# Kernel optimization log

Hardware: AMD Instinct MI355X
Metric: run time of the kernel (lower is better)

## Reference

```python
import jax, jax.numpy as jnp
from jax import lax
import numpy as np

D_MODEL = 1024
BATCH = 2
SEQ = 8192
DEPTH = 1
DEC_BATCH = 128
DEC_SEQ = 4

MIX_W = D_MODEL
M_WIDTH = MIX_W // 2
M_HEADS = 4
M_DV = M_WIDTH // M_HEADS
M_DK = M_DV // 2
QK_W = 2 * M_HEADS * M_DK
CONV_W = 4
CHUNK = 128
A_WIDTH = MIX_W - M_WIDTH
A_HEADS = 8
A_HD = A_WIDTH // A_HEADS
A_KV = 2
A_GROUP = A_HEADS // A_KV
KV_W = A_KV * A_HD
WINDOW = 128
D_FF = 4 * D_MODEL
P_DIM = 256
PROJ_W = QK_W + 2 * M_WIDTH + 2 * M_HEADS + A_WIDTH + 2 * KV_W
EPS = 1e-6


F32 = jnp.float32


def rms_norm(x, g):
    xf = x.astype(F32)
    y = xf * lax.rsqrt(jnp.mean(xf * xf, axis=-1, keepdims=True) + EPS)
    return (y * g.astype(F32)).astype(x.dtype)


def split_projection(z):
    sizes = (QK_W, M_WIDTH, M_WIDTH, 2 * M_HEADS, A_WIDTH, KV_W, KV_W)
    cuts = [int(c) for c in np.cumsum(sizes)[:-1]]
    return jnp.split(z, cuts, axis=-1)


def short_conv(u, buf, w):
    T = u.shape[1]
    up = jnp.concatenate([buf.astype(u.dtype), u], axis=1)
    out = sum(w[j] * up[:, j:j + T] for j in range(CONV_W))
    return jax.nn.silu(out), up[:, T:]


def mlstm_heads(qk, v, gates, b_gates):
    B, T, _ = qk.shape
    q, k = jnp.split(qk, 2, axis=-1)
    q = q.reshape(B, T, M_HEADS, M_DK).transpose(0, 2, 1, 3).astype(F32) * (M_DK ** -0.5)
    k = k.reshape(B, T, M_HEADS, M_DK).transpose(0, 2, 1, 3).astype(F32)
    v = v.reshape(B, T, M_HEADS, M_DV).transpose(0, 2, 1, 3).astype(F32)
    g = gates.astype(F32) + b_gates.astype(F32)
    ig = g[..., :M_HEADS].transpose(0, 2, 1)
    lf = jax.nn.log_sigmoid(g[..., M_HEADS:]).transpose(0, 2, 1)
    return q, k, v, ig, lf


def mlstm_chunk(state, blk):
    c_prev, n_prev, m_prev = state
    q, k, v, ig, lf = blk
    L = q.shape[2]
    b = jnp.cumsum(lf, axis=-1)
    causal = jnp.tril(jnp.ones((L, L), dtype=bool))
    log_d = jnp.where(causal, b[..., :, None] - b[..., None, :] + ig[..., None, :], -jnp.inf)
    log_inter = b + m_prev[..., None]
    m_t = jnp.maximum(log_inter, jnp.max(log_d, axis=-1))
    w_intra = jnp.exp(log_d - m_t[..., None])
    w_inter = jnp.exp(log_inter - m_t)
    s = jnp.einsum('bhtd,bhsd->bhts', q, k) * w_intra
    num = jnp.einsum('bhts,bhsv->bhtv', s, v) + w_inter[..., None] * jnp.einsum('bhtd,bhdv->bhtv', q, c_prev)
    den = jnp.sum(s, axis=-1) + w_inter * jnp.einsum('bhtd,bhd->bht', q, n_prev)
    h = num / jnp.maximum(jnp.abs(den), jnp.exp(-m_t))[..., None]
    b_last = b[..., -1]
    log_w = b_last[..., None] - b + ig
    m_new = jnp.maximum(b_last + m_prev, jnp.max(log_w, axis=-1))
    w_k = jnp.exp(log_w - m_new[..., None])
    decay = jnp.exp(b_last + m_prev - m_new)
    c_new = decay[..., None, None] * c_prev + jnp.einsum('bhs,bhsd,bhsv->bhdv', w_k, k, v)
    n_new = decay[..., None] * n_prev + jnp.einsum('bhs,bhsd->bhd', w_k, k)
    return (c_new, n_new, m_new), h


def mlstm_prompt(q, k, v, ig, lf):
    B, H, T, _ = q.shape
    nc = T // CHUNK

    def to_chunks(a):
        return jnp.moveaxis(a.reshape((B, H, nc, CHUNK) + a.shape[3:]), 2, 0)

    init = (jnp.zeros((B, H, M_DK, M_DV), F32), jnp.zeros((B, H, M_DK), F32), jnp.zeros((B, H), F32))
    final, h = lax.scan(mlstm_chunk, init, tuple(to_chunks(a) for a in (q, k, v, ig, lf)))
    h = jnp.moveaxis(h, 0, 2).reshape(B, H, T, M_DV)
    return final, h


def mlstm_output(h, o, g):
    B, H, T, _ = h.shape
    hn = h * lax.rsqrt(jnp.mean(h * h, axis=-1, keepdims=True) + EPS)
    hn = hn * g.astype(F32).reshape(M_HEADS, 1, M_DV)
    hn = hn.transpose(0, 2, 1, 3).reshape(B, T, M_WIDTH)
    return (jax.nn.sigmoid(o.astype(F32)) * hn).astype(o.dtype)


def alibi_slopes():
    return jnp.exp2(-8.0 * jnp.arange(1, A_HEADS + 1, dtype=F32) / A_HEADS).reshape(A_KV, A_GROUP)


def sink_softmax(scores, sinks):
    s = sinks.astype(F32).reshape(A_KV, A_GROUP)[:, :, None, None]
    m = jnp.maximum(jnp.max(scores, axis=-1, keepdims=True), s)
    e = jnp.exp(scores - m)
    return e / (jnp.sum(e, axis=-1, keepdims=True) + jnp.exp(s - m))


def swa_prompt(q, k, v, sinks):
    B, T = q.shape[:2]
    nb = T // WINDOW
    qb = q.reshape(B, nb, WINDOW, A_KV, A_GROUP, A_HD).astype(F32)
    kb = k.reshape(B, nb, WINDOW, A_KV, A_HD).astype(F32)
    vb = v.reshape(B, nb, WINDOW, A_KV, A_HD).astype(F32)
    pad = ((0, 0), (1, 0), (0, 0), (0, 0), (0, 0))
    kk = jnp.concatenate([jnp.pad(kb, pad)[:, :-1], kb], axis=2)
    vv = jnp.concatenate([jnp.pad(vb, pad)[:, :-1], vb], axis=2)
    qi = jnp.arange(WINDOW)[:, None] + WINDOW
    si = jnp.arange(2 * WINDOW)[None, :]
    d = qi - si
    band = (d >= 0) & (d <= WINDOW)
    not_first = jnp.arange(nb)[:, None, None] > 0
    valid = band[None] & (not_first | (si >= WINDOW)[None])
    scores = jnp.einsum('bnqkgd,bnskd->bnkgqs', qb, kk) * (A_HD ** -0.5)
    scores = scores - alibi_slopes()[:, :, None, None] * d.astype(F32)
    scores = jnp.where(valid[None, :, None, None], scores, -jnp.inf)
    p = sink_softmax(scores, sinks)
    out = jnp.einsum('bnkgqs,bnskd->bnqkgd', p, vv)
    return out.reshape(B, T, A_WIDTH)


def swa_sample(q, k, v, k_buf, v_buf, sinks):
    B, T = q.shape[:2]
    k_all = jnp.concatenate([k_buf.astype(k.dtype), k], axis=1)
    v_all = jnp.concatenate([v_buf.astype(v.dtype), v], axis=1)
    qi = jnp.arange(T)[:, None] + WINDOW
    si = jnp.arange(WINDOW + T)[None, :]
    d = qi - si
    valid = (d >= 0) & (d <= WINDOW)
    qh = q.reshape(B, T, A_KV, A_GROUP, A_HD).astype(F32)
    scores = jnp.einsum('bqkgd,bskd->bkgqs', qh, k_all.astype(F32)) * (A_HD ** -0.5)
    scores = scores - alibi_slopes()[:, :, None, None] * d.astype(F32)
    scores = jnp.where(valid, scores, -jnp.inf)
    p = sink_softmax(scores, sinks)
    out = jnp.einsum('bkgqs,bskd->bqkgd', p, v_all.astype(F32)).reshape(B, T, A_WIDTH)
    return out, k_all[:, T:], v_all[:, T:]


def decoder_layer(x, p, lp, state):
    B, T, _ = x.shape
    xn = rms_norm(x, lp['norm_mix_pre'])
    qk_raw, v_m, o_m, gates, q_a, k_a, v_a = split_projection(xn @ lp['w_in'])
    q_a = q_a.reshape(B, T, A_HEADS, A_HD)
    k_a = k_a.reshape(B, T, A_KV, A_HD)
    v_a = v_a.reshape(B, T, A_KV, A_HD)
    if state is None:
        conv_buf = jnp.zeros((B, CONV_W - 1, QK_W), x.dtype)
    else:
        c0, n0, m0, conv_buf, k_buf, v_buf = state
    qk, conv_new = short_conv(qk_raw, conv_buf, lp['conv_w'])
    q, k, v, ig, lf = mlstm_heads(qk, v_m, gates, lp['b_gates'])
    if state is None:
        (c_new, n_new, m_new), h = mlstm_prompt(q, k, v, ig, lf)
        att = swa_prompt(q_a, k_a, v_a, lp['attn_sinks'])
        k_new, v_new = k_a[:, -WINDOW:], v_a[:, -WINDOW:]
    else:
        init = (c0.astype(F32), n0.astype(F32), m0.astype(F32))
        (c_new, n_new, m_new), h = mlstm_chunk(init, (q, k, v, ig, lf))
        att, k_new, v_new = swa_sample(q_a, k_a, v_a, k_buf, v_buf, lp['attn_sinks'])
    y_m = mlstm_output(h, o_m, lp['mlstm_norm'])
    y_a = rms_norm(att.astype(x.dtype), lp['attn_norm'])
    mix = jnp.concatenate([y_m, y_a], axis=-1) @ lp['w_out']
    x = x + rms_norm(mix, lp['norm_mix_post'])
    u = rms_norm(x, lp['norm_ffn_pre'])
    f = jnp.square(jax.nn.relu(u @ lp['w_up'])) @ lp['w_down']
    x = x + rms_norm(f, lp['norm_ffn_post'])
    x = x + jax.nn.sigmoid(x @ lp['w_pgate']) * (p @ lp['w_pproj'])
    return x, (c_new, n_new, m_new, conv_new, k_new, v_new)


def setup_inputs(seed: int = 0) -> dict:
    key = jax.random.key(seed)
    ks = jax.random.split(key, 26)

    def nrm(k, shape, s):
        return jax.random.normal(k, shape, F32) * s

    def gain(k, width):
        return 1.0 + 0.1 * jax.random.normal(k, (DEPTH, width), F32)

    b_i = nrm(ks[0], (DEPTH, M_HEADS), 0.1)
    b_f = 3.0 + nrm(ks[1], (DEPTH, M_HEADS), 0.5)
    return {
        'x_prompt': nrm(ks[2], (BATCH, SEQ, D_MODEL), 1.0),
        'x_sample': nrm(ks[3], (DEC_BATCH, DEC_SEQ, D_MODEL), 1.0),
        'p_prompt': nrm(ks[4], (DEPTH, BATCH, SEQ, P_DIM), 1.0),
        'p_sample': nrm(ks[5], (DEPTH, DEC_BATCH, DEC_SEQ, P_DIM), 1.0),
        'state_mlstm_c': nrm(ks[6], (DEPTH, DEC_BATCH, M_HEADS, M_DK, M_DV), 0.5),
        'state_mlstm_n': nrm(ks[7], (DEPTH, DEC_BATCH, M_HEADS, M_DK), 1.0),
        'state_mlstm_m': nrm(ks[8], (DEPTH, DEC_BATCH, M_HEADS), 1.0),
        'state_mlstm_conv': nrm(ks[9], (DEPTH, DEC_BATCH, CONV_W - 1, QK_W), 1.0),
        'cache_swa_k': nrm(ks[10], (DEPTH, DEC_BATCH, WINDOW, A_KV, A_HD), 1.0),
        'cache_swa_v': nrm(ks[11], (DEPTH, DEC_BATCH, WINDOW, A_KV, A_HD), 1.0),
        'norm_mix_pre': gain(ks[12], D_MODEL),
        'w_in': nrm(ks[13], (DEPTH, D_MODEL, PROJ_W), D_MODEL ** -0.5),
        'b_gates': jnp.concatenate([b_i, b_f], axis=-1),
        'conv_w': nrm(ks[14], (DEPTH, CONV_W, QK_W), CONV_W ** -0.5),
        'mlstm_norm': gain(ks[15], M_WIDTH),
        'attn_sinks': nrm(ks[16], (DEPTH, A_HEADS), 1.0),
        'attn_norm': gain(ks[17], A_WIDTH),
        'w_out': nrm(ks[18], (DEPTH, MIX_W, D_MODEL), MIX_W ** -0.5),
        'norm_mix_post': gain(ks[19], D_MODEL),
        'norm_ffn_pre': gain(ks[20], D_MODEL),
        'w_up': nrm(ks[21], (DEPTH, D_MODEL, D_FF), D_MODEL ** -0.5),
        'w_down': nrm(ks[22], (DEPTH, D_FF, D_MODEL), D_FF ** -0.5),
        'norm_ffn_post': gain(ks[23], D_MODEL),
        'w_pgate': nrm(ks[24], (DEPTH, D_MODEL, D_MODEL), D_MODEL ** -0.5),
        'w_pproj': nrm(ks[25], (DEPTH, P_DIM, D_MODEL), P_DIM ** -0.5),
    }


def reference(x_prompt, x_sample, p_prompt, p_sample, state_mlstm_c, state_mlstm_n, state_mlstm_m,
              state_mlstm_conv, cache_swa_k, cache_swa_v, norm_mix_pre, w_in, b_gates, conv_w,
              mlstm_norm, attn_sinks, attn_norm, w_out, norm_mix_post, norm_ffn_pre, w_up, w_down,
              norm_ffn_post, w_pgate, w_pproj):
    hp, hs = x_prompt, x_sample
    new_p = [[] for _ in range(6)]
    new_s = [[] for _ in range(6)]
    for i in range(DEPTH):
        lp = {
            'norm_mix_pre': norm_mix_pre[i], 'w_in': w_in[i], 'b_gates': b_gates[i],
            'conv_w': conv_w[i], 'mlstm_norm': mlstm_norm[i], 'attn_sinks': attn_sinks[i],
            'attn_norm': attn_norm[i], 'w_out': w_out[i], 'norm_mix_post': norm_mix_post[i],
            'norm_ffn_pre': norm_ffn_pre[i], 'w_up': w_up[i], 'w_down': w_down[i],
            'norm_ffn_post': norm_ffn_post[i], 'w_pgate': w_pgate[i], 'w_pproj': w_pproj[i],
        }
        hp, sp = decoder_layer(hp, p_prompt[i], lp, None)
        st = (state_mlstm_c[i], state_mlstm_n[i], state_mlstm_m[i], state_mlstm_conv[i],
              cache_swa_k[i], cache_swa_v[i])
        hs, ss = decoder_layer(hs, p_sample[i], lp, st)
        for lst, a in zip(new_p, sp):
            lst.append(a)
# ... rest of the reference not shown
```

## Files before the change

kernel.hip:

```cpp
#include <hip/hip_runtime.h>
#include <hip/hip_cooperative_groups.h>
#include <cstdio>
#include <cstdint>
namespace cg = cooperative_groups;
namespace pg8 {
#define PG8_LAS __attribute__((address_space(3)))
typedef unsigned short bf16_t;
typedef short bf16x8 __attribute__((ext_vector_type(8)));
typedef float f32x4 __attribute__((ext_vector_type(4)));
typedef unsigned u32x4 __attribute__((ext_vector_type(4)));
constexpr int BM = 256, BK = 64, HALF = 128, HTB = HALF * BK * 2  , STAGE_BYTES = 8 * HTB, NXCD = 8, WGM = 8;

__host__ __device__ __forceinline__ int lds_byte(int r, int c) { const int st = (r >> 4) * 2 + (c >> 5), rr = r & 15, cc = c & 31, ob = rr * 64 + cc * 2; return st * 1024 + (ob ^ (((ob >> 9) & 1) << 5)); }
__host__ __device__ __forceinline__ void stage_rc(int b, int& R, int& C) { const int st = b / 1024, sb = b % 1024, swz = sb ^ (((sb >> 9) & 1) << 5); R = (st >> 1) * 16 + swz / 64; C = (st & 1) * 32 + (swz % 64) / 2; }
__host__ __device__ __forceinline__ int perm32(int rho) { const int n = rho >> 4, i = rho & 15; return 8 * (i >> 2) + 4 * n + (i & 3); }

struct Unit { int pm, pn; };
struct Gemm { const bf16_t* A; const bf16_t* Bt; int M, N, K; };

struct StaticOrder {
    int nM, nN, nwg, G, c;
    __host__ __device__ void init(int M, int N, int G_, int c_) { nM = M / BM; nN = N / BM; nwg = nM * nN; G = G_; c = c_; }
    __host__ __device__ bool next(int i, Unit& u) const {
        const long L = (long)i * G + c; if (L >= nwg) return false;
// ... 646 lines not shown
#pragma unroll
        for (int rg = 0; rg < 4; ++rg) { const int v = vt * 32 + 8 * rg + 4 * hi;
            u32x2 o; o.x = pk2(acc[vt][4 * rg] * rn * g4[rg][0], acc[vt][4 * rg + 1] * rn * g4[rg][1]); o.y = pk2(acc[vt][4 * rg + 2] * rn * g4[rg][2], acc[vt][4 * rg + 3] * rn * g4[rg][3]);
            *(LAS u32x2*)(STG + l32 * 136 + v) = o; } }
    LDS_WAIT(); asm volatile("" ::: "memory");
#pragma unroll
    for (int i = 0; i < 8; ++i) { const int rr = 4 * i + (lane >> 4), ch = lane & 15; const u32x4 hw = *(const LAS u32x4*)(STG + rr * 136 + ch * 8); const u32x4 ow = ogr[i];
        u32x4 y;
#pragma unroll
        for (int e = 0; e < 4; ++e) y[e] = pk2(sigmoidf_(bflo(ow[e])) * bflo(hw[e]), sigmoidf_(bfhi(ow[e])) * bfhi(hw[e]));
        *(u32x4*)(YMIX + (size_t)(row0 + tb * 32 + rr) * DM + h * 128 + ch * 8) = y; }
    __syncthreads();
}
#define XB_TMO      128
#define XB_XCNT(j)  (256  + 64 * (j))
#define XB_XSUB(j)  (1280 + 64 * (j))
#define XB_XGEN(j)  (2304 + 64 * (j))
#define XB_TOP      3328
#define XB_TOPGEN   3392
#define XCD_BAR_WORDS 3456
#define XB_SPIN_CAP (1u << 18)

__device__ __forceinline__ unsigned xb_ld(unsigned* p)              { return __hip_atomic_load(p, __ATOMIC_RELAXED, __HIP_MEMORY_SCOPE_AGENT); }
__device__ __forceinline__ unsigned xb_add(unsigned* p, unsigned v) { return __hip_atomic_fetch_add(p, v, __ATOMIC_RELAXED, __HIP_MEMORY_SCOPE_AGENT); }
__device__ __forceinline__ unsigned xb_xcc_id() { return (unsigned)__builtin_amdgcn_s_getreg((3 << 11) | 20) & 0xFu; }
#define XB_SPIN(cond, bar) do { unsigned _sp = 0; while (cond) { __builtin_amdgcn_s_sleep(1); \
    if ((++_sp & 255u) == 0u) { if (xb_ld(&(bar)[XB_TMO])) break; if (_sp > XB_SPIN_CAP) { atomicAdd(&(bar)[XB_TMO], 1u); break; } } } } while (0)

struct XcdBarrier {
    unsigned* bar; unsigned x;
    volatile LAS unsigned* st;
};

__device__ __forceinline__ XcdBarrier xcd_barrier_post(unsigned* bar, volatile LAS unsigned* st) {
    XcdBarrier b; b.bar = bar; b.x = xb_xcc_id(); b.st = st;
    if (threadIdx.x == 0) (void)xb_add(&bar[XB_XCNT(b.x)], 1u);
    return b;
}
__device__ __forceinline__ void xcd_barrier_complete(unsigned* bar, unsigned x, unsigned& nloc, unsigned& nx) {
    const unsigned G = gridDim.x * gridDim.y * gridDim.z;
    unsigned sum, cnt, mine, sp = 0u;
    for (;;) {
        sum = 0u; cnt = 0u; mine = 0u;
#pragma unroll
        for (unsigned j = 0; j < 16; ++j) { const unsigned c = xb_ld(&bar[XB_XCNT(j)]); sum += c; cnt += (c > 0u) ? 1u : 0u; mine = (j == x) ? c : mine; }
        if (sum == G) break;
        __builtin_amdgcn_s_sleep(1);
        if ((++sp & 255u) == 0u) { if (xb_ld(&bar[XB_TMO])) break; if (sp > XB_SPIN_CAP) { atomicAdd(&bar[XB_TMO], 1u); break; } }
    }
    nloc = mine > 0u ? mine : 1u; nx = cnt > 0u ? cnt : 1u;
}

__device__ __forceinline__ void xcd_barrier(const XcdBarrier& b) {
    asm volatile("s_waitcnt vmcnt(0)" ::: "memory");
    __syncthreads();
    if (threadIdx.x == 0) {
        unsigned* bar = b.bar;
        __builtin_amdgcn_s_waitcnt(0);
        unsigned nloc = b.st[0], nx = b.st[1];
        if (nloc == 0u) { xcd_barrier_complete(bar, b.x, nloc, nx); b.st[0] = nloc; b.st[1] = nx; }
        const unsigned old = xb_add(&bar[XB_XSUB(b.x)], 1u);
        const unsigned gen = old / nloc;
        if (old + 1u == (gen + 1u) * nloc) {
            __builtin_amdgcn_fence(__ATOMIC_RELEASE, "agent");
            asm volatile("s_waitcnt vmcnt(0)" ::: "memory");
            const unsigned og = xb_add(&bar[XB_TOP], 1u);
            const unsigned tg = og / nx;
            if (og + 1u == (tg + 1u) * nx) xb_add(&bar[XB_TOPGEN], 1u);
            else XB_SPIN(xb_ld(&bar[XB_TOPGEN]) == tg, bar);
            __builtin_amdgcn_fence(__ATOMIC_ACQUIRE, "agent");
            xb_add(&bar[XB_XGEN(b.x)], 1u);
            asm volatile("s_waitcnt vmcnt(0)" ::: "memory");
        } else {
            XB_SPIN(xb_ld(&bar[XB_XGEN(b.x)]) == gen, bar);
            __builtin_amdgcn_fence(__ATOMIC_ACQUIRE, "agent");
            asm volatile("s_waitcnt vmcnt(0)" ::: "memory");
        }
    }
    __syncthreads();
}
__device__ __forceinline__ void swa_prompt_unit(const Args& a, LAS unsigned char* lds, int unit, int tid, int lane, int wave) {
    unsigned char* ws = a.ws;
    const bf16* Z = (const bf16*)(ws + WS_Z); bf16* YMIX = (bf16*)(ws + WS_ACTA);
    const int q4 = unit & 3, n = (unit >> 2) & 63, b = unit >> 8;
    LAS bf16* KL = (LAS bf16*)lds; LAS unsigned* VT32 = (LAS unsigned*)(lds + 46080); LAS float* SSP = (LAS float*)(lds + 89088);
    const int tok0 = n * 128 - 128 + q4 * 32;
    bf16x8 qf[4];
    { const int hq_ = wave, l32_ = lane & 31, hi_ = lane >> 5; const size_t row_ = (size_t)(b * SEQ + n * 128 + q4 * 32 + l32_);
#pragma unroll
      for (int d0 = 0; d0 < 4; ++d0) qf[d0] = *(const bf16x8*)(Z + row_ * NZ + ZQA + hq_ * 64 + d0 * 16 + 8 * hi_); }
#pragma unroll
    for (int i = 0; i < 5; ++i) { const int idx = tid + NTHR * i, ch = idx & 7, rk = idx >> 3, kv = rk / 160, lk = rk % 160, tok = tok0 + lk;
        u32x4 w = {0u, 0u, 0u, 0u}; if (tok >= 0) w = *(const u32x4*)(Z + (size_t)(b * SEQ + tok) * NZ + ZKA + kv * 64 + ch * 8);
        *(LAS u32x4*)(KL + (kv * 160 + lk) * 72 + ch * 8) = w; }
#pragma unroll
    for (int i = 0; i < 3; ++i) { const int idx = tid + NTHR * i;
        if (idx < 1280) { const int ch = idx & 7, rest = idx >> 3, kv = rest / 80, kp = rest % 80, tok = tok0 + 2 * kp;
            u32x4 a0 = {0u, 0u, 0u, 0u}, b0 = {0u, 0u, 0u, 0u};
            if (tok >= 0) { const bf16* p = Z + (size_t)(b * SEQ + tok) * NZ + ZVA + kv * 64 + ch * 8; a0 = *(const u32x4*)p; b0 = *(const u32x4*)(p + NZ); }
            LAS unsigned* d = VT32 + (kv * 64 + ch * 8) * 84 + kp;
#pragma unroll
            for (int e = 0; e < 4; ++e) { d[(2 * e) * 84] = (a0[e] & 0xffffu) | (b0[e] << 16); d[(2 * e + 1) * 84] = (a0[e] >> 16) | (b0[e] & 0xffff0000u); } } }
    __syncthreads();
    const int hq = wave, kv = hq >> 2, l32 = lane & 31, hi = lane >> 5;
    const float slope = exp2f(-(float)(hq + 1)), L2E = 1.4426950408889634f, sink2 = a.in[15][hq] * L2E;
    const LAS bf16* VT = (const LAS bf16*)VT32;
    const size_t row = (size_t)(b * SEQ + n * 128 + q4 * 32 + l32);
    f32x16 O[2];
    {
        float mrun = sink2, ls = 0.f;
        O[0] = (f32x16){}; O[1] = (f32x16){};
#pragma unroll 1
        for (int j = 0; j < 5; ++j) {
            f32x16 S = {};
#pragma unroll
            for (int d0 = 0; d0 < 4; ++d0) { const bf16x8 A = *(const LAS bf16x8*)(KL + (kv * 160 + 32 * j + l32) * 72 + d0 * 16 + 8 * hi);
                S = __builtin_amdgcn_mfma_f32_32x32x16_bf16(A, qf[d0], S, 0, 0, 0); }
            float mx = mrun;
#pragma unroll
            for (int r = 0; r < 16; ++r) { const int lk = 32 * j + crow(r, hi); const int dist = 128 + l32 - lk;
                const bool valid = dist >= 0 && dist <= 128 && (n > 0 || q4 * 32 + lk >= 128);
                const float sc = valid ? (S[r] * 0.125f - slope * (float)dist) * L2E : -INFINITY; S[r] = sc; mx = fmaxf(mx, sc); }
            mx = fmaxf(mx, __shfl_xor(mx, 32));
            const float alpha = __builtin_amdgcn_exp2f(mrun - mx); mrun = mx;
            float lt = 0.f;
#pragma unroll
            for (int r = 0; r < 16; ++r) { const float e = __builtin_amdgcn_exp2f(S[r] - mx); S[r] = e; lt += e; }
            ls = ls * alpha + lt;
            u32x4 pb0, pb1;
#pragma unroll
            for (int e = 0; e < 4; ++e) { pb0[e] = pk2(S[2 * e], S[2 * e + 1]); pb1[e] = pk2(S[8 + 2 * e], S[8 + 2 * e + 1]); }
#pragma unroll
            for (int dt = 0; dt < 2; ++dt) { const LAS bf16* vp = VT + (kv * 64 + dt * 32 + l32) * 168 + 32 * j + 4 * hi;
                const u32x2 x0 = *(const LAS u32x2*)vp, x1 = *(const LAS u32x2*)(vp + 8), x2 = *(const LAS u32x2*)(vp + 16), x3 = *(const LAS u32x2*)(vp + 24);
                const u32x4 A0 = {x0.x, x0.y, x1.x, x1.y}, A1 = {x2.x, x2.y, x3.x, x3.y};
#pragma unroll
                for (int r = 0; r < 16; ++r) O[dt][r] *= alpha;
                O[dt] = __builtin_amdgcn_mfma_f32_32x32x16_bf16(__builtin_bit_cast(bf16x8, A0), __builtin_bit_cast(bf16x8, pb0), O[dt], 0, 0, 0);
                O[dt] = __builtin_amdgcn_mfma_f32_32x32x16_bf16(__builtin_bit_cast(bf16x8, A1), __builtin_bit_cast(bf16x8, pb1), O[dt], 0, 0, 0); } }
        ls += __shfl_xor(ls, 32); ls += __builtin_amdgcn_exp2f(sink2 - mrun);
        const float il = 1.f / ls; float ss = 0.f;
#pragma unroll
        for (int dt = 0; dt < 2; ++dt)
#pragma unroll
            for (int r = 0; r < 16; ++r) { O[dt][r] *= il; ss += O[dt][r] * O[dt][r]; }
        ss += __shfl_xor(ss, 32);
        if (hi == 0) SSP[hq * 32 + l32] = ss;
    }
    __syncthreads();
    const float* ga = a.in[16];
    {
        float tot = 0.f;
#pragma unroll
        for (int q = 0; q < 8; ++q) tot += SSP[q * 32 + l32];
        const float rn = 1.f / sqrtf(tot * (1.f / 512.f) + EPS);
#pragma unroll
        for (int dt = 0; dt < 2; ++dt)
#pragma unroll
            for (int rg = 0; rg < 4; ++rg) { const int col = hq * 64 + dt * 32 + 8 * rg + 4 * hi; const f32x4 g4 = *(const f32x4*)(ga + col);
                u32x2 o; o.x = pk2(O[dt][4 * rg] * rn * g4[0], O[dt][4 * rg + 1] * rn * g4[1]); o.y = pk2(O[dt][4 * rg + 2] * rn * g4[2], O[dt][4 * rg + 3] * rn * g4[3]);
                *(u32x2*)(YMIX + row * DM + 512 + col) = o; }
    }
    __syncthreads();
}

__device__ __forceinline__ void mlstm_sample_prefetch(const Args& a, int unit, int tid, float (&cs)[16]) {
    const int dg = tid >> 7, v = tid & 127; const float* C0 = a.in[4] + (size_t)unit * 8192;
#pragma unroll
    for (int dd = 0; dd < 16; ++dd) cs[dd] = C0[(dg * 16 + dd) * 128 + v];
}
__device__ __forceinline__ void mlstm_sample_unit(const Args& a, LAS unsigned char* lds, int unit, int tid, int lane, int wave, const float (&cs)[16]) {
    unsigned char* ws = a.ws;
    const bf16* Z = (const bf16*)(ws + WS_Z); const float* GATES = (const float*)(ws + WS_GATES); bf16* YMIX = (bf16*)(ws + WS_ACTA);
    const int b = unit >> 2, h = unit & 3; const int rowb = MP + b * 4;
    LAS float* QS = (LAS float*)lds; LAS float* KS = QS + 256; LAS float* VS = QS + 512; LAS float* SR = QS + 1024; LAS float* QN = QS + 1040; LAS float* RED = QS + 1048; LAS float* PART = QS + 1056;
    const float* bg = a.in[12];
    const float m0 = a.in[6][unit];
    float ig[4], bc[4], av[4], Mt[4]; float run = 0.f, pm = -INFINITY;
#pragma unroll
    for (int t = 0; t < 4; ++t) { const float* gp = GATES + (size_t)(rowb + t) * 8; ig[t] = gp[h] + bg[h]; const float gf = gp[4 + h] + bg[4 + h];
        run += fminf(gf, 0.f) - log1pf(expf(-fabsf(gf))); bc[t] = run; av[t] = ig[t] - run; pm = fmaxf(pm, av[t]); Mt[t] = fmaxf(m0, pm); }
    const float blast = bc[3], mnew = fmaxf(blast + m0, blast + pm), decay = expf(blast + m0 - mnew);
    float wk[4];
#pragma unroll
    for (int s = 0; s < 4; ++s) wk[s] = expf(blast + av[s] - mnew);
    {
        const int t = tid >> 7, cl = tid & 127; const int col = cl < 64 ? h * 64 + cl : 256 + h * 64 + (cl - 64);
        const float* cb = a.in[7] + (size_t)b * 3 * 512; const float* cw = a.in[13];
        float x = 0.f, raw = 0.f;
#pragma unroll
        for (int j = 0; j < 4; ++j) { const int i = t + j; const float u = i < 3 ? cb[i * 512 + col] : bf2f(Z[(size_t)(rowb + i - 3) * NZ + ZQK + col]); x += cw[j * 512 + col] * u; if (j == 3) raw = u; }
        x = x * sigmoidf_(x);
        if (cl < 64) QS[t * 64 + cl] = x * 0.125f; else KS[t * 64 + cl - 64] = x;
        if (t >= 1) a.out[O_CONVS + ((size_t)b * 3 + (t - 1)) * 512 + col] = raw;
        VS[t * 128 + cl] = bf2f(Z[(size_t)(rowb + t) * NZ + ZV + h * 128 + cl]);
    }
    __syncthreads();
    if (tid < 16) { const int t = tid >> 2, s = tid & 3; float d = 0.f;
#pragma unroll 8
        for (int e = 0; e < 64; ++e) d += QS[t * 64 + e] * KS[s * 64 + e];
        SR[tid] = d; }
    else if (tid < 20) { const int t = tid - 16; const float* n0 = a.in[5] + (size_t)unit * 64; float d = 0.f;
#pragma unroll 8
        for (int e = 0; e < 64; ++e) d += QS[t * 64 + e] * n0[e];
        QN[t] = d; }
    else if (tid >= 64 && tid < 128) { const int d = tid - 64; float nn = decay * a.in[5][(size_t)unit * 64 + d];
#pragma unroll
        for (int s = 0; s < 4; ++s) nn += wk[s] * KS[s * 64 + d];
        a.out[O_NS + (size_t)unit * 64 + d] = nn; }
    if (tid == 0) a.out[O_MS + unit] = mnew;
    {
        const int dg = tid >> 7, v = tid & 127;
        float* CN = a.out + O_CS + (size_t)unit * 8192;
        float vv[4], part[4] = {0.f, 0.f, 0.f, 0.f};
#pragma unroll
        for (int s = 0; s < 4; ++s) vv[s] = VS[s * 128 + v] * wk[s];
#pragma unroll
        for (int dd = 0; dd < 16; ++dd) { const int d = dg * 16 + dd; const float c = cs[dd]; float cn = decay * c;
#pragma unroll
            for (int s = 0; s < 4; ++s) { part[s] += QS[s * 64 + d] * c; cn += KS[s * 64 + d] * vv[s]; }
            CN[d * 128 + v] = cn; }
#pragma unroll
        for (int t = 0; t < 4; ++t) PART[(dg * 4 + t) * 128 + v] = part[t];
    }
    __syncthreads();
    {
        const int t = tid >> 7, v = tid & 127;
        const float Mtt = t == 0 ? Mt[0] : t == 1 ? Mt[1] : t == 2 ? Mt[2] : Mt[3];
        const float bct = t == 0 ? bc[0] : t == 1 ? bc[1] : t == 2 ? bc[2] : bc[3];
        const float winter = expf(m0 - Mtt);
        const float qC = PART[(0 * 4 + t) * 128 + v] + PART[(1 * 4 + t) * 128 + v] + PART[(2 * 4 + t) * 128 + v] + PART[(3 * 4 + t) * 128 + v];
        float num = winter * qC, den = winter * QN[t];
#pragma unroll
        for (int s = 0; s < 4; ++s) { const float w = (s <= t) ? SR[t * 4 + s] * expf(av[s] - Mtt) : 0.f; num += w * VS[s * 128 + v]; den += w; }
        const float hv = num / fmaxf(fabsf(den), expf(-(bct + Mtt)));
        const float ssw = wave_sum(hv * hv);
        if (lane == 0) RED[wave] = ssw;
        __syncthreads();
        const float tot = RED[2 * t] + RED[2 * t + 1];
        const float y = hv / sqrtf(tot * (1.f / 128.f) + EPS) * a.in[14][h * 128 + v] * sigmoidf_(bf2f(Z[(size_t)(rowb + t) * NZ + ZO + h * 128 + v]));
        YMIX[(size_t)(rowb + t) * DM + h * 128 + v] = (bf16)(pk2(y, 0.f) & 0xffffu);
    }
    __syncthreads();
// ... 223 lines not shown
__device__ __forceinline__ void skinny_gemm128(LAS unsigned char* lds, const bf16* A, const bf16* Bt, int N, int K, const Epi& E, int tid, int lane, int wave, int first = -1, int stride = 0) {
    constexpr int KC = 256, PITCH = KC * 2 + 16, APC = KC / 8, NA = 128 * APC / NTHR, NB = 64 * APC / NTHR;
    LAS unsigned char* AS = lds; LAS unsigned char* BS = lds + 128 * PITCH;
    const int ntiles = 4 * (N / 64), l32 = lane & 31, hi = lane >> 5, nch = K / KC, rbk = wave >> 1, cbk = wave & 1;
    if (first < 0) { first = blockIdx.x; stride = gridDim.x; }
    for (int tile = first; tile < ntiles; tile += stride) {
        const int r0 = (tile & 3) * 128, c0 = (tile >> 2) * 64;
        f32x16 acc = {};
        u32x4 ra[NA], rb[NB];
#define SK_LOADG(chk) do { \
        _Pragma("unroll") for (int i = 0; i < NA; ++i) { const int p = tid + NTHR * i, row = p / APC, pc = p % APC; ra[i] = *(const u32x4*)(A + (size_t)(r0 + row) * K + (chk) * KC + pc * 8); } \
        _Pragma("unroll") for (int i = 0; i < NB; ++i) { const int p = tid + NTHR * i, row = p / APC, pc = p % APC; rb[i] = *(const u32x4*)(Bt + (size_t)(c0 + row) * K + (chk) * KC + pc * 8); } } while (0)
        SK_LOADG(0);
        for (int ch = 0; ch < nch; ++ch) {
#pragma unroll
            for (int i = 0; i < NA; ++i) { const int p = tid + NTHR * i, row = p / APC, pc = p % APC; *(LAS u32x4*)(AS + row * PITCH + pc * 16) = ra[i]; }
#pragma unroll
            for (int i = 0; i < NB; ++i) { const int p = tid + NTHR * i, row = p / APC, pc = p % APC; *(LAS u32x4*)(BS + row * PITCH + pc * 16) = rb[i]; }
            if (ch + 1 < nch) SK_LOADG(ch + 1);
            __syncthreads();
#pragma unroll
            for (int s = 0; s < KC / 16; ++s) { const int koff = (s * 16 + 8 * hi) * 2;
                const bf16x8 b = *(const LAS bf16x8*)(BS + (cbk * 32 + l32) * PITCH + koff), a = *(const LAS bf16x8*)(AS + (rbk * 32 + l32) * PITCH + koff);
                acc = __builtin_amdgcn_mfma_f32_32x32x16_bf16(b, a, acc, 0, 0, 0); }
            __syncthreads();
        }
#undef SK_LOADG
#pragma unroll
        for (int rg = 0; rg < 4; ++rg) E(r0 + rbk * 32 + l32, c0 + cbk * 32 + 8 * rg + 4 * hi, (f32x4){acc[4 * rg], acc[4 * rg + 1], acc[4 * rg + 2], acc[4 * rg + 3]});
    }
}
constexpr int N_PHASES = 11;
__global__ void __launch_bounds__(NTHR) hymba_fwd(Args args) {
    extern __shared__ __attribute__((aligned(16))) unsigned char lds_raw[];
    LAS unsigned char* lds = (LAS unsigned char*)lds_raw;
    const int tid = threadIdx.x, lane = tid & 63, wave = __builtin_amdgcn_readfirstlane(tid >> 6);
    const int G = gridDim.x, bx = blockIdx.x;
    unsigned char* ws = args.ws;
    const int lo = args.ph_lo, hi = args.ph_hi;
#ifndef PHMASK
#define PHMASK 0x7ff
#endif
#define IN(k) (((PHMASK >> (k)) & 1) && lo <= (k) && (k) < hi)
    if (tid < 256) ((LAS unsigned*)(lds + 131072))[tid] = 0u;
    __syncthreads();
    XcdBarrier bar; bar.bar = (unsigned*)(ws + WS_CTL); bar.x = 0; bar.st = nullptr;
    if (args.coop) bar = xcd_barrier_post((unsigned*)(ws + WS_CTL), (volatile LAS unsigned*)(lds + MISC_OFF) + 8);
    if (args.pad == 0x5a5a) cg::this_grid().sync();
#define SEAM(k) do { if (args.coop && IN((k) + 1)) { xcd_barrier(bar); } } while (0)
    bf16* ACTA = (bf16*)(ws + WS_ACTA);
    if (IN(0)) { p0_prologue(args, lds, tid, lane, wave); SEAM(0); }
    if (IN(1)) {
        const int skf = (G == 256) ? (bx >= 64 ? bx - 64 : (1 << 28)) : bx, sks = (G == 256) ? 192 : G;
        { SkBf16 E{(bf16*)(ws + WS_Z) + (size_t)MP * NZ, NZ, 0}; skinny_gemm<512>(lds, ACTA + (size_t)MP * DM, (const bf16*)(ws + WS_WIN), NZ, DM, E, tid, lane, wave, skf, sks); }
        { SkBf16 E{(bf16*)(ws + WS_PP) + (size_t)MP * DM, DM, 0}; skinny_gemm<256>(lds, (const bf16*)(ws + WS_PBF) + (size_t)MP * PD, (const bf16*)(ws + WS_WPP), DM, PD, E, tid, lane, wave, skf, sks); }
        { pg8::Gemm g{ACTA, (const bf16*)(ws + WS_WIN), MP, NZ, DM}; pg8::StaticOrder S; S.init(MP, NZ, G, bx);
          pg8::EpiBf16<0> E{(bf16*)(ws + WS_Z), NZ};
          pg8::gemm_phase<pg8::EpiBf16<0>, pg8::StaticOrder, true, true>(lds, g, S, E); }
        { pg8::Gemm g{(const bf16*)(ws + WS_PBF), (const bf16*)(ws + WS_WPP), MP, DM, PD}; pg8::StaticOrder S; S.init(MP, DM, 192, bx >= 64 ? bx - 64 : 1 << 20);
          pg8::EpiBf16<0> E{(bf16*)(ws + WS_PP), DM};
          pg8::gemm_phase<pg8::EpiBf16<0>, pg8::StaticOrder, true, true>(lds, g, S, E); }
        SEAM(1);
    }
    if (IN(2)) {
        if (G == 256) {
            float cs0[16], cs1[16]; f32x4 kq[4], vq[4];
            mlstm_sample_prefetch(args, bx, tid, cs0); mlstm_sample_prefetch(args, bx + 256, tid, cs1); swa_sample_prefetch(args, bx, tid, kq, vq);
            mlstm_b1_unit(args, lds, bx, tid, lane, wave); mlstm_b1_unit(args, lds, bx + 256, tid, lane, wave);
            mlstm_sample_unit(args, lds, bx, tid, lane, wave, cs0); mlstm_sample_unit(args, lds, bx + 256, tid, lane, wave, cs1);
            swa_sample_unit(args, lds, bx, tid, lane, wave, kq, vq);
        } else {
            for (int u = bx; u < 512; u += G) mlstm_b1_unit(args, lds, u, tid, lane, wave);
            for (int u = bx; u < 512; u += G) { float cs0[16]; mlstm_sample_prefetch(args, u, tid, cs0); mlstm_sample_unit(args, lds, u, tid, lane, wave, cs0); }
            for (int u = bx; u < 256; u += G) { f32x4 kq[4], vq[4]; swa_sample_prefetch(args, u, tid, kq, vq); swa_sample_unit(args, lds, u, tid, lane, wave, kq, vq); }
        }
        SEAM(2);
    }
    if (IN(3)) {
        if (!(args.pad & 1)) mlstm_scan(args, tid);
        if (bx >= 129) { transpose_items(args, lds, IT_EARLY, IT_ALL, (bx - 129) * NWAVES + wave, (G - 129) * NWAVES, lane, wave); __syncthreads(); }
        if (!(args.pad & 2)) {
            if (G == 256) {
                const int vcu = (bx & 7) * 32 + (bx >> 3);
                swa_prompt_unit(args, lds, 2 * vcu, tid, lane, wave); swa_prompt_unit(args, lds, 2 * vcu + 1, tid, lane, wave);
            } else for (int u = bx; u < 512; u += G) swa_prompt_unit(args, lds, u, tid, lane, wave);
        }
        if (!(args.pad & 4)) { misc_outputs(args, tid); swa_sample_norm(args, lane, wave); }
        SEAM(3);
    }
    if (IN(4)) {
        for (int u = 2 * bx; u < 512; u += 2 * G) mlstm_b3_pair(args, lds, u, tid, lane, wave);
        { SkBf16 E{(bf16*)(ws + WS_MIXS), DM, 0}; skinny_gemm<512>(lds, ACTA + (size_t)MP * DM, (const bf16*)(ws + WS_WOUT), DM, DM, E, tid, lane, wave); }
        SEAM(4);
    }
    if (IN(5)) {
        rowpass_mix(args, lane, wave);
        pg8::Gemm g{ACTA, (const bf16*)(ws + WS_WOUT), MP, DM, DM}; pg8::StaticOrder S; S.init(MP, DM, G, bx);
        unsigned* cb = (unsigned*)(ws + WS_CTL + 16384); float* xb = (float*)(ws + WS_XBUF);
        pg8::EpiMixNorm E{args.in[18], args.in[19], (bf16*)(ws + WS_D1P), ACTA, DM, EPS, pg8::RowSumSq{xb, cb}, pg8::RowSumSq{xb + 65536, cb + 4096}};
        pg8::gemm_phase<pg8::EpiMixNorm, pg8::StaticOrder, false, true>(lds, g, S, E);
        SEAM(6);
    }
    if (IN(7)) {
        { SkBf16 E2{(bf16*)(ws + WS_H) + (size_t)MP * FF, FF, 2}; skinny_gemm128(lds, ACTA + (size_t)MP * DM, (const bf16*)(ws + WS_WUP), FF, DM, E2, tid, lane, wave); }
        pg8::Gemm g{ACTA, (const bf16*)(ws + WS_WUP), MP, FF, DM}; pg8::StaticOrder S; S.init(MP, FF, G, bx);
        pg8::EpiBf16<2> E{(bf16*)(ws + WS_H), FF};
        pg8::gemm_phase<pg8::EpiBf16<2>, pg8::StaticOrder, true, true>(lds, g, S, E);
        SEAM(7);
    }
    if (IN(8)) {
        { SkNormX E2{(float*)(ws + WS_XBUF) + 196608, (unsigned*)(ws + WS_CTL + 16384) + 12288, (const bf16*)(ws + WS_D1S), args.in[22], ACTA + (size_t)MP * DM};
          skinny_gemm<512>(lds, (const bf16*)(ws + WS_H) + (size_t)MP * FF, (const bf16*)(ws + WS_WDN), DM, FF, E2, tid, lane, wave); }
        pg8::Gemm g{(const bf16*)(ws + WS_H), (const bf16*)(ws + WS_WDN), MP, DM, FF}; pg8::StaticOrder S; S.init(MP, DM, G, bx);
        pg8::EpiFfnNorm E{(const bf16*)(ws + WS_D1P), args.in[22], ACTA, DM, EPS, pg8::RowSumSq{(float*)(ws + WS_XBUF) + 131072, (unsigned*)(ws + WS_CTL + 16384) + 8192}};
        pg8::gemm_phase<pg8::EpiFfnNorm, pg8::StaticOrder, false, true>(lds, g, S, E);
        SEAM(9);
    }
    if (IN(10)) {
        const bf16* X2 = ACTA;
        { SkFinal E{args.out + (size_t)MP * DM, (const bf16*)(ws + WS_PP) + (size_t)MP * DM, X2 + (size_t)MP * DM}; skinny_gemm<512>(lds, X2 + (size_t)MP * DM, (const bf16*)(ws + WS_WPG), DM, DM, E, tid, lane, wave); }
        pg8::Gemm g{X2, (const bf16*)(ws + WS_WPG), MP, DM, DM}; pg8::StaticOrder S; S.init(MP, DM, G, bx);
        pg8::EpiFinal E{args.out, (const bf16*)(ws + WS_PP), X2, DM};
        pg8::gemm_phase<pg8::EpiFinal, pg8::StaticOrder, true, true>(lds, g, S, E);
    }
#undef IN
#undef SEAM
}

#ifndef REP_MASK
#define REP_MASK 0
#endif
#ifndef REP_SKIP
#define REP_SKIP 0
#endif
#ifndef MK_SINGLE
#define MK_SINGLE 1
#endif
extern "C" void kernel_launch(void* const* d_in, const int* in_sizes, int n_in, void* d_out, int out_size, void* d_ws, size_t ws_size, hipStream_t stream) {
    static int grid = 0;
    if (grid == 0) {
        if (n_in != 25 || out_size != (int)O_END || ws_size < WS_END) { fprintf(stderr, "kernel_launch: unexpected shapes: n_in %d out %d ws %zu\n", n_in, out_size, ws_size); grid = -1; return; }
        int dev = 0, cus = 0, per_cu = 0;
        hipGetDevice(&dev); hipDeviceGetAttribute(&cus, hipDeviceAttributeMultiprocessorCount, dev);
        if (hipFuncSetAttribute((const void*)hymba_fwd, hipFuncAttributeMaxDynamicSharedMemorySize, LDS_BYTES) != hipSuccess) { fprintf(stderr, "kernel_launch: hipFuncSetAttribute failed\n"); grid = -1; return; }
        hipOccupancyMaxActiveBlocksPerMultiprocessor(&per_cu, (const void*)hymba_fwd, NTHR, LDS_BYTES);
        (void)hipGetLastError();
        if (per_cu < 1) per_cu = 1;
        grid = cus * 1;
        fprintf(stderr, "kernel_launch: cus %d per_cu %d grid %d\n", cus, per_cu, grid);
    }
    if (grid < 0) return;
    if (hipMemsetAsync((char*)d_ws + WS_CTL, 0, CTL_BYTES, stream) != hipSuccess) { fprintf(stderr, "kernel_launch: memset failed\n"); return; }
    Args a{};
    for (int i = 0; i < 25; ++i) a.in[i] = (const float*)d_in[i];
    a.out = (float*)d_out; a.ws = (unsigned char*)d_ws;
#if MK_SINGLE
    a.ph_lo = 0; a.ph_hi = N_PHASES; a.coop = 1;
    void* kargs[] = {&a};
    hipError_t e = hipLaunchCooperativeKernel((const void*)hymba_fwd, dim3(grid), dim3(NTHR), kargs, LDS_BYTES, stream);
    if (e != hipSuccess) fprintf(stderr, "cooperative launch failed: %s (grid %d)\n", hipGetErrorString(e), grid);
#else
    for (int p = 0; p < N_PHASES; ++p) { a.ph_lo = p; a.ph_hi = p + 1; a.coop = 0;
        for (int r = 0; r < (((REP_MASK >> p) & 1) ? 2 : 1); ++r) { a.pad = r ? REP_SKIP : 0; hipLaunchKernelGGL(hymba_fwd, dim3(grid), dim3(NTHR), LDS_BYTES, stream, a); } }
#endif
}
```

Baseline: 683.8 us.

## Widen SWA prompt work unit to 64 queries sharing one K/V LDS tile

Each sliding-window attention prompt unit now covers 64 query rows (two 32-row blocks) instead of 32, staging a 192-key K/V window in LDS once and reusing it for both query blocks. This removes the redundant reload of overlapping K/V rows that two separate 32-query units each fetched, and halves the number of units per block. In exchange it uses more LDS and registers (two output accumulator sets), which may reduce occupancy or cause spills.

New measurement: 677.7 us. Within noise of the previous version (-0.9%).

```diff
diff --git a/kernel.hip b/kernel.hip
--- a/kernel.hip
+++ b/kernel.hip
@@ -752,44 +752,44 @@
 __device__ __forceinline__ void swa_prompt_unit(const Args& a, LAS unsigned char* lds, int unit, int tid, int lane, int wave) {
     unsigned char* ws = a.ws;
     const bf16* Z = (const bf16*)(ws + WS_Z); bf16* YMIX = (bf16*)(ws + WS_ACTA);
-    const int q4 = unit & 3, n = (unit >> 2) & 63, b = unit >> 8;
-    LAS bf16* KL = (LAS bf16*)lds; LAS unsigned* VT32 = (LAS unsigned*)(lds + 46080); LAS float* SSP = (LAS float*)(lds + 89088);
-    const int tok0 = n * 128 - 128 + q4 * 32;
-    bf16x8 qf[4];
-    { const int hq_ = wave, l32_ = lane & 31, hi_ = lane >> 5; const size_t row_ = (size_t)(b * SEQ + n * 128 + q4 * 32 + l32_);
-#pragma unroll
-      for (int d0 = 0; d0 < 4; ++d0) qf[d0] = *(const bf16x8*)(Z + row_ * NZ + ZQA + hq_ * 64 + d0 * 16 + 8 * hi_); }
-#pragma unroll
-    for (int i = 0; i < 5; ++i) { const int idx = tid + NTHR * i, ch = idx & 7, rk = idx >> 3, kv = rk / 160, lk = rk % 160, tok = tok0 + lk;
-        u32x4 w = {0u, 0u, 0u, 0u}; if (tok >= 0) w = *(const u32x4*)(Z + (size_t)(b * SEQ + tok) * NZ + ZKA + kv * 64 + ch * 8);
-        *(LAS u32x4*)(KL + (kv * 160 + lk) * 72 + ch * 8) = w; }
-#pragma unroll
-    for (int i = 0; i < 3; ++i) { const int idx = tid + NTHR * i;
-        if (idx < 1280) { const int ch = idx & 7, rest = idx >> 3, kv = rest / 80, kp = rest % 80, tok = tok0 + 2 * kp;
-            u32x4 a0 = {0u, 0u, 0u, 0u}, b0 = {0u, 0u, 0u, 0u};
-            if (tok >= 0) { const bf16* p = Z + (size_t)(b * SEQ + tok) * NZ + ZVA + kv * 64 + ch * 8; a0 = *(const u32x4*)p; b0 = *(const u32x4*)(p + NZ); }
-            LAS unsigned* d = VT32 + (kv * 64 + ch * 8) * 84 + kp;
-#pragma unroll
-            for (int e = 0; e < 4; ++e) { d[(2 * e) * 84] = (a0[e] & 0xffffu) | (b0[e] << 16); d[(2 * e + 1) * 84] = (a0[e] >> 16) | (b0[e] & 0xffff0000u); } } }
-    __syncthreads();
+    const int half = unit & 1, n = (unit >> 1) & 63, b = unit >> 7;
+    LAS bf16* KL = (LAS bf16*)lds; LAS unsigned* VT32 = (LAS unsigned*)(lds + 55296); LAS float* SSP = (LAS float*)(lds + 106496);
+    const int tok0 = n * 128 - 128 + half * 64;
     const int hq = wave, kv = hq >> 2, l32 = lane & 31, hi = lane >> 5;
+    bf16x8 qf[2][4];
+#pragma unroll
+    for (int qb = 0; qb < 2; ++qb) { const size_t row_ = (size_t)(b * SEQ + n * 128 + half * 64 + qb * 32 + l32);
+#pragma unroll
+        for (int d0 = 0; d0 < 4; ++d0) qf[qb][d0] = *(const bf16x8*)(Z + row_ * NZ + ZQA + hq * 64 + d0 * 16 + 8 * hi); }
+#pragma unroll
+    for (int i = 0; i < 6; ++i) { const int idx = tid + NTHR * i, ch = idx & 7, rk = idx >> 3, kvv = rk / 192, lk = rk % 192, tok = tok0 + lk;
+        u32x4 w = {0u, 0u, 0u, 0u}; if (tok >= 0) w = *(const u32x4*)(Z + (size_t)(b * SEQ + tok) * NZ + ZKA + kvv * 64 + ch * 8);
+        *(LAS u32x4*)(KL + (kvv * 192 + lk) * 72 + ch * 8) = w; }
+#pragma unroll
+    for (int i = 0; i < 3; ++i) { const int idx = tid + NTHR * i, ch = idx & 7, rest = idx >> 3, kvv = rest / 96, kp = rest % 96, tok = tok0 + 2 * kp;
+        u32x4 a0 = {0u, 0u, 0u, 0u}, b0 = {0u, 0u, 0u, 0u};
+        if (tok >= 0) { const bf16* p = Z + (size_t)(b * SEQ + tok) * NZ + ZVA + kvv * 64 + ch * 8; a0 = *(const u32x4*)p; b0 = *(const u32x4*)(p + NZ); }
+        LAS unsigned* d = VT32 + (kvv * 64 + ch * 8) * 100 + kp;
+#pragma unroll
+        for (int e = 0; e < 4; ++e) { d[(2 * e) * 100] = (a0[e] & 0xffffu) | (b0[e] << 16); d[(2 * e + 1) * 100] = (a0[e] >> 16) | (b0[e] & 0xffff0000u); } }
+    __syncthreads();
     const float slope = exp2f(-(float)(hq + 1)), L2E = 1.4426950408889634f, sink2 = a.in[15][hq] * L2E;
     const LAS bf16* VT = (const LAS bf16*)VT32;
-    const size_t row = (size_t)(b * SEQ + n * 128 + q4 * 32 + l32);
-    f32x16 O[2];
-    {
+    f32x16 O[2][2];
+#pragma unroll
+    for (int qb = 0; qb < 2; ++qb) {
         float mrun = sink2, ls = 0.f;
-        O[0] = (f32x16){}; O[1] = (f32x16){};
+        O[qb][0] = (f32x16){}; O[qb][1] = (f32x16){};
 #pragma unroll 1
         for (int j = 0; j < 5; ++j) {
             f32x16 S = {};
 #pragma unroll
-            for (int d0 = 0; d0 < 4; ++d0) { const bf16x8 A = *(const LAS bf16x8*)(KL + (kv * 160 + 32 * j + l32) * 72 + d0 * 16 + 8 * hi);
-                S = __builtin_amdgcn_mfma_f32_32x32x16_bf16(A, qf[d0], S, 0, 0, 0); }
+            for (int d0 = 0; d0 < 4; ++d0) { const bf16x8 A = *(const LAS bf16x8*)(KL + (kv * 192 + qb * 32 + 32 * j + l32) * 72 + d0 * 16 + 8 * hi);
+                S = __builtin_amdgcn_mfma_f32_32x32x16_bf16(A, qf[qb][d0], S, 0, 0, 0); }
             float mx = mrun;
 #pragma unroll
-            for (int r = 0; r < 16; ++r) { const int lk = 32 * j + crow(r, hi); const int dist = 128 + l32 - lk;
-                const bool valid = dist >= 0 && dist <= 128 && (n > 0 || q4 * 32 + lk >= 128);
+            for (int r = 0; r < 16; ++r) { const int lk = qb * 32 + 32 * j + crow(r, hi); const int dist = 128 + l32 - 32 * j - crow(r, hi);
+                const bool valid = dist >= 0 && dist <= 128 && (n > 0 || half * 64 + lk >= 128);
                 const float sc = valid ? (S[r] * 0.125f - slope * (float)dist) * L2E : -INFINITY; S[r] = sc; mx = fmaxf(mx, sc); }
             mx = fmaxf(mx, __shfl_xor(mx, 32));
             const float alpha = __builtin_amdgcn_exp2f(mrun - mx); mrun = mx;
@@ -801,34 +801,36 @@
 #pragma unroll
             for (int e = 0; e < 4; ++e) { pb0[e] = pk2(S[2 * e], S[2 * e + 1]); pb1[e] = pk2(S[8 + 2 * e], S[8 + 2 * e + 1]); }
 #pragma unroll
-            for (int dt = 0; dt < 2; ++dt) { const LAS bf16* vp = VT + (kv * 64 + dt * 32 + l32) * 168 + 32 * j + 4 * hi;
+            for (int dt = 0; dt < 2; ++dt) { const LAS bf16* vp = VT + (kv * 64 + dt * 32 + l32) * 200 + qb * 32 + 32 * j + 4 * hi;
                 const u32x2 x0 = *(const LAS u32x2*)vp, x1 = *(const LAS u32x2*)(vp + 8), x2 = *(const LAS u32x2*)(vp + 16), x3 = *(const LAS u32x2*)(vp + 24);
                 const u32x4 A0 = {x0.x, x0.y, x1.x, x1.y}, A1 = {x2.x, x2.y, x3.x, x3.y};
 #pragma unroll
-                for (int r = 0; r < 16; ++r) O[dt][r] *= alpha;
-                O[dt] = __builtin_amdgcn_mfma_f32_32x32x16_bf16(__builtin_bit_cast(bf16x8, A0), __builtin_bit_cast(bf16x8, pb0), O[dt], 0, 0, 0);
-                O[dt] = __builtin_amdgcn_mfma_f32_32x32x16_bf16(__builtin_bit_cast(bf16x8, A1), __builtin_bit_cast(bf16x8, pb1), O[dt], 0, 0, 0); } }
+                for (int r = 0; r < 16; ++r) O[qb][dt][r] *= alpha;
+                O[qb][dt] = __builtin_amdgcn_mfma_f32_32x32x16_bf16(__builtin_bit_cast(bf16x8, A0), __builtin_bit_cast(bf16x8, pb0), O[qb][dt], 0, 0, 0);
+                O[qb][dt] = __builtin_amdgcn_mfma_f32_32x32x16_bf16(__builtin_bit_cast(bf16x8, A1), __builtin_bit_cast(bf16x8, pb1), O[qb][dt], 0, 0, 0); } }
         ls += __shfl_xor(ls, 32); ls += __builtin_amdgcn_exp2f(sink2 - mrun);
         const float il = 1.f / ls; float ss = 0.f;
 #pragma unroll
         for (int dt = 0; dt < 2; ++dt)
 #pragma unroll
-            for (int r = 0; r < 16; ++r) { O[dt][r] *= il; ss += O[dt][r] * O[dt][r]; }
+            for (int r = 0; r < 16; ++r) { O[qb][dt][r] *= il; ss += O[qb][dt][r] * O[qb][dt][r]; }
         ss += __shfl_xor(ss, 32);
-        if (hi == 0) SSP[hq * 32 + l32] = ss;
+        if (hi == 0) SSP[hq * 64 + qb * 32 + l32] = ss;
     }
     __syncthreads();
     const float* ga = a.in[16];
-    {
+#pragma unroll
+    for (int qb = 0; qb < 2; ++qb) {
         float tot = 0.f;
 #pragma unroll
-        for (int q = 0; q < 8; ++q) tot += SSP[q * 32 + l32];
+        for (int q = 0; q < 8; ++q) tot += SSP[q * 64 + qb * 32 + l32];
         const float rn = 1.f / sqrtf(tot * (1.f / 512.f) + EPS);
+        const size_t row = (size_t)(b * SEQ + n * 128 + half * 64 + qb * 32 + l32);
 #pragma unroll
         for (int dt = 0; dt < 2; ++dt)
 #pragma unroll
             for (int rg = 0; rg < 4; ++rg) { const int col = hq * 64 + dt * 32 + 8 * rg + 4 * hi; const f32x4 g4 = *(const f32x4*)(ga + col);
-                u32x2 o; o.x = pk2(O[dt][4 * rg] * rn * g4[0], O[dt][4 * rg + 1] * rn * g4[1]); o.y = pk2(O[dt][4 * rg + 2] * rn * g4[2], O[dt][4 * rg + 3] * rn * g4[3]);
+                u32x2 o; o.x = pk2(O[qb][dt][4 * rg] * rn * g4[0], O[qb][dt][4 * rg + 1] * rn * g4[1]); o.y = pk2(O[qb][dt][4 * rg + 2] * rn * g4[2], O[qb][dt][4 * rg + 3] * rn * g4[3]);
                 *(u32x2*)(YMIX + row * DM + 512 + col) = o; }
     }
     __syncthreads();
@@ -1218,8 +1220,8 @@
         if (!(args.pad & 2)) {
             if (G == 256) {
                 const int vcu = (bx & 7) * 32 + (bx >> 3);
-                swa_prompt_unit(args, lds, 2 * vcu, tid, lane, wave); swa_prompt_unit(args, lds, 2 * vcu + 1, tid, lane, wave);
-            } else for (int u = bx; u < 512; u += G) swa_prompt_unit(args, lds, u, tid, lane, wave);
+                swa_prompt_unit(args, lds, vcu, tid, lane, wave);
+            } else for (int u = bx; u < 256; u += G) swa_prompt_unit(args, lds, u, tid, lane, wave);
         }
         if (!(args.pad & 4)) { misc_outputs(args, tid); swa_sample_norm(args, lane, wave); }
         SEAM(3);
```
